# Performance work log

Measured on AMD Instinct MI355X. Metric: run time of the kernel, lower is better.

Reference implementation:

```python
import jax, jax.numpy as jnp
from jax import lax
import numpy as np

D_MODEL = 1024
BATCH = 4
SEQ = 8192
DEPTH = 4

GRID_W = 64
CTX_LEN = 256
MIX_WIDTH = D_MODEL
ATTN_WIDTH = MIX_WIDTH // 2
POOL_WIDTH = MIX_WIDTH // 4
CONV_WIDTH = MIX_WIDTH - ATTN_WIDTH - POOL_WIDTH
NOPE_DIM = 128
ROPE_DIM = 64
V_DIM = 128
MLA_HEADS = ATTN_WIDTH // V_DIM
Q_RANK = D_MODEL // 4
KV_RANK = D_MODEL // 8
QK_DIM = NOPE_DIM + ROPE_DIM
SOFTMAX_SCALE = QK_DIM ** -0.5
ROPE_THETA = 10000.0
POOL_WINDOWS = (2, 4, 8, 16)
POOL_GROUPS = len(POOL_WINDOWS)
POOL_CH = POOL_WIDTH // POOL_GROUPS
CONV_K = 3
D_FF = ((8 * D_MODEL // 3 + 127) // 128) * 128
Q_BLOCK = 128
EPS = 1e-6
IN_SIZES = (Q_RANK, KV_RANK, ROPE_DIM, POOL_WIDTH, CONV_WIDTH, CONV_WIDTH, CONV_WIDTH)
IN_WIDTH = sum(IN_SIZES)
IN_SPLITS = tuple(int(s) for s in np.cumsum(IN_SIZES)[:-1])


def rmsnorm(x, g):
    xf = x.astype(jnp.float32)
    y = xf * lax.rsqrt(jnp.mean(xf * xf, axis=-1, keepdims=True) + EPS)
    return (y * g.astype(jnp.float32)).astype(x.dtype)


def adaln(cvec, w, b):
    m = jax.nn.silu(cvec) @ w + b
    m = m.reshape(-1, 1, 6 * D_MODEL)
    return jnp.split(m, 6, axis=-1)


def axial_rope_tables(n_tokens):
    rows = n_tokens // GRID_W
    row = jnp.repeat(jnp.arange(rows), GRID_W).astype(jnp.float32)
    col = jnp.tile(jnp.arange(GRID_W), rows).astype(jnp.float32)
    n_freq = ROPE_DIM // 4
    inv = ROPE_THETA ** (-jnp.arange(n_freq, dtype=jnp.float32) / n_freq)
    ar = row[:, None] * inv
    ac = col[:, None] * inv
    ang = jnp.concatenate([ar, ar, ac, ac], axis=-1)
    return jnp.cos(ang), jnp.sin(ang)


def apply_axial_rope(x, cos, sin):
    n_freq = ROPE_DIM // 4
    xr = x.reshape(x.shape[:-1] + (2, 2, n_freq))
    rot = jnp.stack([-xr[..., 1, :], xr[..., 0, :]], axis=-2).reshape(x.shape)
    return x * cos.astype(x.dtype) + rot * sin.astype(x.dtype)


def dwconv3(u, w):
    up = jnp.pad(u, ((0, 0), (1, 1), (0, 0)))
    return up[:, :-2] * w[0] + up[:, 1:-1] * w[1] + up[:, 2:] * w[2]


def mixer_features(h, w_in, qc_g, kvc_g, w_q_up, w_kv_up, qn_g, qr_g, kn_g, kr_g, rope):
    b, n, _ = h.shape
    q_lat, kv_lat, k_rope, pool_in, gate_b, gate_c, conv_in = jnp.split(h @ w_in, IN_SPLITS, axis=-1)
    q = (rmsnorm(q_lat, qc_g) @ w_q_up).reshape(b, n, MLA_HEADS, QK_DIM)
    kv = (rmsnorm(kv_lat, kvc_g) @ w_kv_up).reshape(b, n, MLA_HEADS, NOPE_DIM + V_DIM)
    q_nope = rmsnorm(q[..., :NOPE_DIM], qn_g)
    q_rope = rmsnorm(q[..., NOPE_DIM:], qr_g)
    k_nope = rmsnorm(kv[..., :NOPE_DIM], kn_g)
    v = kv[..., NOPE_DIM:]
    k_rope = rmsnorm(k_rope, kr_g)
    if rope is not None:
        cos, sin = rope
        q_rope = apply_axial_rope(q_rope, cos[:, None, :], sin[:, None, :])
        k_rope = apply_axial_rope(k_rope, cos, sin)
    attn_in = (q_nope * SOFTMAX_SCALE, q_rope * SOFTMAX_SCALE, k_nope, k_rope, v)
    return attn_in, (pool_in, gate_b, gate_c, conv_in)


def attend(q_nope, q_rope, k_nope, k_rope, v):
    s = jnp.einsum('bqhd,bkhd->bhqk', q_nope, k_nope) + jnp.einsum('bqhr,bkr->bhqk', q_rope, k_rope)
    p = jax.nn.softmax(s.astype(jnp.float32), axis=-1).astype(v.dtype)
    o = jnp.einsum('bhqk,bkhd->bqhd', p, v)
    return o.reshape(o.shape[0], o.shape[1], ATTN_WIDTH)


def blocked_attention(q_nope, q_rope, k_nope, k_rope, v):
    b, n = q_nope.shape[:2]
    nblk = n // Q_BLOCK
    qn = q_nope.reshape(b, nblk, Q_BLOCK, MLA_HEADS, NOPE_DIM).swapaxes(0, 1)
    qr = q_rope.reshape(b, nblk, Q_BLOCK, MLA_HEADS, ROPE_DIM).swapaxes(0, 1)
    o = lax.map(lambda qs: attend(qs[0], qs[1], k_nope, k_rope, v), (qn, qr))
    return o.swapaxes(0, 1).reshape(b, n, ATTN_WIDTH)


def multiscale_pool(p, w, scale):
    b, n, _ = p.shape
    cs = jnp.pad(jnp.cumsum(p.astype(jnp.float32), axis=1), ((0, 0), (1, 0), (0, 0)))
    t = jnp.arange(n)
    means = []
    for g, win in enumerate(POOL_WINDOWS):
        lo = jnp.clip(t - win // 2, 0, n)
        hi = jnp.clip(t + win // 2, 0, n)
        csg = cs[..., g * POOL_CH:(g + 1) * POOL_CH]
        total = jnp.take(csg, hi, axis=1) - jnp.take(csg, lo, axis=1)
        means.append(total / (hi - lo).astype(jnp.float32)[None, :, None])
    pooled = jnp.stack(means, axis=2).astype(p.dtype)
    diff = pooled - p.reshape(b, n, POOL_GROUPS, POOL_CH)
    y = jnp.einsum('bngc,gcd->bngd', diff, w).reshape(b, n, POOL_WIDTH)
    return y * scale


def mixer_output(attn, other, pool_w, pool_scale, sconv_w, w_o):
    pool_in, gate_b, gate_c, conv_in = other
    pool_out = multiscale_pool(pool_in, pool_w, pool_scale)
    conv_out = gate_b * dwconv3(gate_c * conv_in, sconv_w)
    return jnp.concatenate([attn, pool_out, conv_out], axis=-1) @ w_o


def conv_ffn(h, w_up, w_conv, w_down):
    g, u = jnp.split(h @ w_up, 2, axis=-1)
    return (jax.nn.silu(dwconv3(g, w_conv)) * u) @ w_down


def setup_inputs(seed: int = 0) -> dict:
    key = jax.random.key(seed)
    ks = jax.random.split(key, 24)

    def nrm(k, shape, s):
        return jax.random.normal(k, shape, jnp.float32) * s

    def gain(k, shape):
        return 1.0 + 0.1 * jax.random.normal(k, shape, jnp.float32)

    return {
        'x': nrm(ks[0], (BATCH, SEQ, D_MODEL), 1.0),
        'c': nrm(ks[1], (BATCH, D_MODEL), 1.0),
        'ctx': nrm(ks[2], (BATCH, CTX_LEN, D_MODEL), 1.0),
        'c_ctx': nrm(ks[3], (D_MODEL,), 1.0),
        'ada_w': nrm(ks[4], (DEPTH, D_MODEL, 6 * D_MODEL), 0.5 * D_MODEL ** -0.5),
        'ada_b': nrm(ks[5], (DEPTH, 6 * D_MODEL), 0.02),
        'norm1_g': gain(ks[6], (DEPTH, D_MODEL)),
        'norm2_g': gain(ks[7], (DEPTH, D_MODEL)),
        'w_in': nrm(ks[8], (DEPTH, D_MODEL, IN_WIDTH), D_MODEL ** -0.5),
        'qc_g': gain(ks[9], (DEPTH, Q_RANK)),
        'kvc_g': gain(ks[10], (DEPTH, KV_RANK)),
        'w_q_up': nrm(ks[11], (DEPTH, Q_RANK, MLA_HEADS * QK_DIM), Q_RANK ** -0.5),
        'w_kv_up': nrm(ks[12], (DEPTH, KV_RANK, MLA_HEADS * (NOPE_DIM + V_DIM)), KV_RANK ** -0.5),
        'qn_g': gain(ks[13], (DEPTH, NOPE_DIM)),
        'qr_g': gain(ks[14], (DEPTH, ROPE_DIM)),
        'kn_g': gain(ks[15], (DEPTH, NOPE_DIM)),
        'kr_g': gain(ks[16], (DEPTH, ROPE_DIM)),
        'pool_w': nrm(ks[17], (DEPTH, POOL_GROUPS, POOL_CH, POOL_CH), POOL_CH ** -0.5),
        'pool_scale': gain(ks[18], (DEPTH, POOL_WIDTH)),
        'sconv_w': nrm(ks[19], (DEPTH, CONV_K, CONV_WIDTH), CONV_K ** -0.5),
        'w_o': nrm(ks[20], (DEPTH, MIX_WIDTH, D_MODEL), MIX_WIDTH ** -0.5),
        'ff_up': nrm(ks[21], (DEPTH, D_MODEL, 2 * D_FF), D_MODEL ** -0.5),
        'ff_conv': nrm(ks[22], (DEPTH, CONV_K, D_FF), CONV_K ** -0.5),
        'ff_down': nrm(ks[23], (DEPTH, D_FF, D_MODEL), D_FF ** -0.5),
    }


def reference(x, c, ctx, c_ctx, ada_w, ada_b, norm1_g, norm2_g, w_in, qc_g, kvc_g, w_q_up, w_kv_up,
              qn_g, qr_g, kn_g, kr_g, pool_w, pool_scale, sconv_w, w_o, ff_up, ff_conv, ff_down):
    n = x.shape[1]
    rope = axial_rope_tables(n)
    for i in range(DEPTH):
        feat_w = (w_in[i], qc_g[i], kvc_g[i], w_q_up[i], w_kv_up[i], qn_g[i], qr_g[i], kn_g[i], kr_g[i])
        out_w = (pool_w[i], pool_scale[i], sconv_w[i], w_o[i])
        ffn_w = (ff_up[i], ff_conv[i], ff_down[i])
        sh1x, sc1x, g1x, sh2x, sc2x, g2x = adaln(c, ada_w[i], ada_b[i])
        sh1c, sc1c, g1c, sh2c, sc2c, g2c = adaln(c_ctx, ada_w[i], ada_b[i])

        hx = rmsnorm(x, norm1_g[i]) * (1 + sc1x) + sh1x
        hc = rmsnorm(ctx, norm1_g[i]) * (1 + sc1c) + sh1c
        (qn_x, qr_x, kn_x, kr_x, v_x), rest_x = mixer_features(hx, *feat_w, rope)
        (qn_c, qr_c, kn_c, kr_c, v_c), rest_c = mixer_features(hc, *feat_w, None)

        k_nope = jnp.concatenate([kn_x, kn_c], axis=1)
        k_rope = jnp.concatenate([kr_x, kr_c], axis=1)
        v = jnp.concatenate([v_x, v_c], axis=1)
        attn_x = blocked_attention(qn_x, qr_x, k_nope, k_rope, v)
        x = x + g1x * mixer_output(attn_x, rest_x, *out_w)
        x = x + g2x * conv_ffn(rmsnorm(x, norm2_g[i]) * (1 + sc2x) + sh2x, *ffn_w)

        if i < DEPTH - 1:
            attn_c = attend(qn_c, qr_c, kn_c, kr_c, v_c)
            ctx = ctx + g1c * mixer_output(attn_c, rest_c, *out_w)
            ctx = ctx + g2c * conv_ffn(rmsnorm(ctx, norm2_g[i]) * (1 + sc2c) + sh2c, *ffn_w)
    return x
```

## Files before the change

### kernel.hip

```cpp
#include <hip/hip_runtime.h>
#include <hip/hip_cooperative_groups.h>
#include <cstdio>
#include <cstdint>
namespace cg = cooperative_groups;

constexpr int DM = 1024, NB = 4, SEQ = 8192, DEPTH = 4, CTXL = 256;
constexpr int TLAT = NB * SEQ, TCTX = NB * CTXL, TT = TLAT + TCTX;
constexpr int INW = 1472, INP = 1536, QRK = 256, KVRK = 128, NHEAD = 4, DQK = 192, DFF = 2816;
constexpr float EPSN = 1e-6f;
__device__ __forceinline__ int tidx() { int t = (int)__builtin_amdgcn_workitem_id_x(); asm volatile("" : "+v"(t)); return t; }
namespace pg8 {
#define PG8_LAS __attribute__((address_space(3)))
typedef unsigned short bf16_t;
typedef short bf16x8 __attribute__((ext_vector_type(8)));
typedef float f32x4 __attribute__((ext_vector_type(4)));
typedef unsigned u32x4 __attribute__((ext_vector_type(4)));
constexpr int BM = 256, BK = 64, HALF = 128, HTB = HALF * BK * 2  , STAGE_BYTES = 8 * HTB, NXCD = 8, WGM = 8;

__host__ __device__ __forceinline__ int lds_byte(int r, int c) { const int st = (r >> 4) * 2 + (c >> 5), rr = r & 15, cc = c & 31, ob = rr * 64 + cc * 2; return st * 1024 + (ob ^ (((ob >> 9) & 1) << 5)); }
__host__ __device__ __forceinline__ void stage_rc(int b, int& R, int& C) { const int st = b / 1024, sb = b % 1024, swz = sb ^ (((sb >> 9) & 1) << 5); R = (st >> 1) * 16 + swz / 64; C = (st & 1) * 32 + (swz % 64) / 2; }
__host__ __device__ __forceinline__ int perm32(int rho) { const int n = rho >> 4, i = rho & 15; return 8 * (i >> 2) + 4 * n + (i & 3); }

struct Unit { int pm, pn, ks; };
struct Gemm { const bf16_t* A; const bf16_t* Bt; int M, N, K, ld; };

struct StaticOrder {
    int nM, nN, nwg, G, c;
    __host__ __device__ void init(int M, int N, int G_, int c_) { nM = M / BM; nN = N / BM; nwg = nM * nN; G = G_; c = c_; }
    int nsplit = 1, pm0 = 0;
    __host__ __device__ bool next(int i, Unit& u) const {
        if (nsplit > 1) { const long Ls = (long)i * G + c; if (Ls >= (long)nwg * nsplit) return false; const int t = (int)(Ls / nsplit); u.ks = (int)(Ls % nsplit); u.pn = t % nN; u.pm = pm0 + t / nN; return true; }
        const long L = (long)i * G + c; if (L >= nwg) return false;
        int wgid = (int)L; { const int q = nwg / NXCD, r = nwg % NXCD, xcd = wgid % NXCD, off = wgid / NXCD; wgid = (xcd < r ? xcd * (q + 1) : r * (q + 1) + (xcd - r) * q) + off; }
        const int nig = WGM * nN, gid = wgid / nig, fm = gid * WGM, gsz = (nM - fm) < WGM ? (nM - fm) : WGM;
        u.pm = fm + ((wgid % nig) % gsz); u.pn = (wgid % nig) / gsz; u.ks = 0; return true;
    }
    __device__ __forceinline__ void a_ready(const Unit&) const {}
    __device__ __forceinline__ void done(const Unit&) const {}
};

__device__ __forceinline__ unsigned cvt_pk_bf16(float lo, float hi) { unsigned r; asm volatile("v_cvt_pk_bf16_f32 %0, %1, %2" : "=v"(r) : "v"(lo), "v"(hi)); return r; }
template <class Epi, class Sched, bool ALIGN_EPI = false, bool SP2 = false>
__device__ __forceinline__ void gemm_phase(PG8_LAS unsigned char* lds, const Gemm g, const Sched& S, const Epi& E) {
    const int tid = tidx(), wid = __builtin_amdgcn_readfirstlane(tid >> 6), lane = tid & 63, wr = wid >> 2, wc = wid & 3, fr = lane & 15, fq = lane >> 4;
    const int K = g.K, nt = K / BK;
    unsigned voffA[2], voffB[2];
#pragma unroll
    for (int i = 0; i < 2; ++i) { int R, C; stage_rc(tid * 16 + i * 8192, R, C); const int Rb = Epi::PERM ? ((R & ~31) + perm32(R & 31)) : R;
        voffA[i] = (unsigned)(R * g.ld + C) * 2u; voffB[i] = (unsigned)(Rb * g.ld + C) * 2u; }
    const size_t kstep = (size_t)(BK * 2);
    const size_t hstep = (size_t)HALF * g.ld * 2, kslice = (size_t)K * 2;
    const size_t tstep = 2 * hstep;
    const unsigned ldsw = (unsigned)wid * 1024u;
    const int aoff = lds_byte(wr * 64 + fr, fq * 8), boff = lds_byte(wc * 32 + fr, fq * 8);
#define PG8_SA(b, h) (((b) * 2 + (h)) * HTB)
#define PG8_SB(b, h) ((4 + (b) * 2 + (h)) * HTB)
#define PG8_STAGE(bufoff, gbase, voff) do { _Pragma("unroll") for (int _i = 0; _i < 2; ++_i) \
        __builtin_amdgcn_global_load_lds((const unsigned*)((const char*)(gbase) + (voff)[_i]), (PG8_LAS unsigned*)(lds + (bufoff) + ldsw + _i * 8192), 16, 0, 0); } while (0)
#define PG8_LDA(dst, b, h) do { _Pragma("unroll") for (int m = 0; m < 4; ++m) _Pragma("unroll") for (int k = 0; k < 2; ++k) dst[m][k] = *(const PG8_LAS bf16x8*)(lds + PG8_SA(b, h) + aoff + m * 2048 + k * 1024); } while (0)
#define PG8_LDB(dst, b, h) do { _Pragma("unroll") for (int n = 0; n < 2; ++n) _Pragma("unroll") for (int k = 0; k < 2; ++k) dst[n][k] = *(const PG8_LAS bf16x8*)(lds + PG8_SB(b, h) + boff + n * 2048 + k * 1024); } while (0)
#define PG8_MMA(ai, bj, At, Bt) do { __builtin_amdgcn_s_setprio(1); _Pragma("unroll") for (int m = 0; m < 4; ++m) _Pragma("unroll") for (int n = 0; n < 2; ++n) _Pragma("unroll") for (int k = 0; k < 2; ++k) \
        acc[ai][bj][m][n] = __builtin_amdgcn_mfma_f32_16x16x32_bf16(Bt[n][k], At[m][k], acc[ai][bj][m][n], 0, 0, 0); __builtin_amdgcn_s_setprio(0); } while (0)
#define PG8_WAIT_V(n) asm volatile("s_waitcnt vmcnt(" #n ")" ::: "memory")
#define PG8_WAIT_L(n) asm volatile("s_waitcnt lgkmcnt(" #n ")" ::: "memory")
// ... 281 lines not shown
#pragma unroll
    for (int d0 = 0; d0 < 4; ++d0) Ow[(long)orow * LDO + d0 * 32 + r32] = f2bf16(o[d0][r] * rli[r]); }
#undef KROW
#undef SLOAD
#undef SWRITE
#undef SWAIT
#undef RESC
}
#undef SBAR
#undef KSWZ
}
#define LAS __attribute__((address_space(3)))
typedef unsigned short bf16;
typedef unsigned v4u __attribute__((ext_vector_type(4)));
typedef unsigned v2u __attribute__((ext_vector_type(2)));
typedef float f32x4 __attribute__((ext_vector_type(4)));
constexpr size_t MiB = 1u << 20;
constexpr size_t WS_MOD = 0, WS_ROPE = 1 * MiB, WS_XC = 2 * MiB, WS_W = 6 * MiB, WS_H = 96 * MiB, WS_Y = 162 * MiB, WS_QL = 261 * MiB, WS_KVL = 278 * MiB,
                 WS_Q = 287 * MiB, WS_KV = 337 * MiB, WS_KR = 403 * MiB, WS_MIX = 408 * MiB, WS_EDGE = 408 * MiB, WS_HID = 162 * MiB, WS_END = 506 * MiB;
constexpr size_t WO_IN = 0, WO_Q = WO_IN + (size_t)INP * DM, WO_KV = WO_Q + (size_t)768 * QRK, WO_O = WO_KV + (size_t)1024 * KVRK, WO_UP = WO_O + (size_t)DM * DM,
                 WO_DN = WO_UP + (size_t)2 * DFF * DM, W_LAYER = WO_DN + (size_t)DM * DFF;
static_assert(WS_W + W_LAYER * 2 * DEPTH <= WS_H && WS_H + (size_t)TT * DM * 2 <= WS_Y && WS_Y + (size_t)TT * INP * 2 <= WS_QL && WS_QL + (size_t)TT * QRK * 2 <= WS_KVL &&
              WS_KVL + (size_t)TT * KVRK * 2 <= WS_Q && WS_Q + (size_t)TT * 768 * 2 <= WS_KV && WS_KV + (size_t)TT * 1024 * 2 <= WS_KR && WS_KR + (size_t)TT * 64 * 2 <= WS_MIX &&
              WS_MIX + (size_t)TT * DM * 2 <= 474 * MiB && WS_EDGE + (size_t)3 * (TT / 64) * 2 * DFF * 4 <= 474 * MiB && WS_HID + (size_t)TT * DFF * 2 <= WS_KR, "d_ws map");
constexpr size_t WS_PART_WO = 344 * MiB;
constexpr size_t WS_PART_DN = 408 * MiB;
constexpr size_t WS_X1A = 376 * MiB, WS_X1B = 474 * MiB;
constexpr int X1_SPLIT = 16384;
static_assert(WS_PART_WO >= WS_HID + (size_t)TT * DFF * 2 && WS_PART_WO + (size_t)8 * TCTX * DM * 4 <= WS_X1A && WS_X1A + (size_t)X1_SPLIT * DM * 2 <= WS_MIX &&
              WS_PART_DN + (size_t)11 * TCTX * DM * 4 <= 474 * MiB && WS_X1B + (size_t)(TLAT - X1_SPLIT) * DM * 2 <= WS_END, "slabs and x1 map");
constexpr size_t EDGE_N = (size_t)(TT / 64) * 2 * DFF;
constexpr int LDS_BYTES = 163840, LDS_ST_OFF = LDS_BYTES - 64;
constexpr size_t WS_BAR = WS_ROPE + 512 * 1024;
constexpr int NPH = 1 + 9 * DEPTH;
static_assert(att::ATTN_LDS <= LDS_ST_OFF, "attention LDS map below the barrier words");

__device__ __forceinline__ unsigned f2bf(float f) { unsigned u = __builtin_bit_cast(unsigned, f); return (u + 0x7fffu + ((u >> 16) & 1u)) >> 16; }
__device__ __forceinline__ unsigned pk2(float lo, float hi) { typedef float f32x2_c __attribute__((ext_vector_type(2))); typedef __bf16 bf16x2_c __attribute__((ext_vector_type(2)));
    const f32x2_c v = {lo, hi}; const bf16x2_c b = __builtin_convertvector(v, bf16x2_c); return __builtin_bit_cast(unsigned, b); }
__device__ __forceinline__ float bflo(unsigned w) { return __builtin_bit_cast(float, w << 16); }
__device__ __forceinline__ float bfhi(unsigned w) { return __builtin_bit_cast(float, w & 0xffff0000u); }
__device__ __forceinline__ float wave_sum(float v) {
    v += __builtin_bit_cast(float, __builtin_amdgcn_update_dpp(0, __builtin_bit_cast(int, v), 0xB1, 0xF, 0xF, true));
    v += __builtin_bit_cast(float, __builtin_amdgcn_update_dpp(0, __builtin_bit_cast(int, v), 0x4E, 0xF, 0xF, true));
    v += __builtin_bit_cast(float, __builtin_amdgcn_update_dpp(0, __builtin_bit_cast(int, v), 0x141, 0xF, 0xF, true));
    v += __builtin_bit_cast(float, __builtin_amdgcn_update_dpp(0, __builtin_bit_cast(int, v), 0x140, 0xF, 0xF, true));
    const float r0 = __builtin_bit_cast(float, __builtin_amdgcn_readlane(__builtin_bit_cast(int, v), 0)), r1 = __builtin_bit_cast(float, __builtin_amdgcn_readlane(__builtin_bit_cast(int, v), 16));
    const float r2 = __builtin_bit_cast(float, __builtin_amdgcn_readlane(__builtin_bit_cast(int, v), 32)), r3 = __builtin_bit_cast(float, __builtin_amdgcn_readlane(__builtin_bit_cast(int, v), 48));
    v = (r0 + r1) + (r2 + r3);
    return v;
}
#define LDS_WAIT() asm volatile("s_waitcnt lgkmcnt(0)" ::: "memory")

#define XB_TMO      128
#define XB_XCNT(j)  (256  + 64 * (j))
#define XB_XSUB(j)  (1280 + 64 * (j))
#define XB_XGEN(j)  (2304 + 64 * (j))
#define XB_TOP      3328
#define XB_TOPGEN   3392
#define XCD_BAR_WORDS 3456
#define XB_SPIN_CAP (1u << 18)

__device__ __forceinline__ unsigned xb_ld(unsigned* p)              { return __hip_atomic_load(p, __ATOMIC_RELAXED, __HIP_MEMORY_SCOPE_AGENT); }
__device__ __forceinline__ unsigned xb_add(unsigned* p, unsigned v) { return __hip_atomic_fetch_add(p, v, __ATOMIC_RELAXED, __HIP_MEMORY_SCOPE_AGENT); }
__device__ __forceinline__ unsigned xb_xcc_id() { return (unsigned)__builtin_amdgcn_s_getreg((3 << 11) | 20) & 0xFu; }
#define XB_SPIN(cond, bar) do { unsigned _sp = 0; while (cond) { __builtin_amdgcn_s_sleep(1); \
    if ((++_sp & 255u) == 0u) { if (xb_ld(&(bar)[XB_TMO])) break; if (_sp > XB_SPIN_CAP) { atomicAdd(&(bar)[XB_TMO], 1u); break; } } } } while (0)
// ... 323 lines not shown
        }
    }
    if (nrows_main < nrows) {
        const float* sc = modL + 4 * 6144 + ch_sc * 1024; const float* sh = modL + 4 * 6144 + ch_sh * 1024;
        for (int r = TLAT + gw; r < nrows; r += NGW) {
            f32x4 v[4], pp_[4][11];
#pragma unroll
            for (int jj = 0; jj < 4; ++jj) { const int cidx = 4 * lane + 256 * jj; v[jj] = *(const f32x4*)(xctx + (size_t)(r - TLAT) * DM + cidx);
#pragma unroll
                for (int s = 0; s < 11; ++s) { const int se = s < nsplit ? s : nsplit - 1; pp_[jj][s] = *(const f32x4*)(P + ((size_t)se * TCTX + (r - TLAT)) * DM + cidx); } }
            float ss = 0.f;
#pragma unroll
            for (int jj = 0; jj < 4; ++jj) { const int cidx = 4 * lane + 256 * jj; f32x4 a = (f32x4){0.f, 0.f, 0.f, 0.f};
#pragma unroll
                for (int s = 0; s < 11; ++s) a += pp_[jj][s] * (s < nsplit ? 1.f : 0.f);
                v[jj] += *(const f32x4*)(pgate + cidx) * a; *(f32x4*)(xctx + (size_t)(r - TLAT) * DM + cidx) = v[jj];
                ss += (v[jj].x * v[jj].x + v[jj].y * v[jj].y) + (v[jj].z * v[jj].z + v[jj].w * v[jj].w); }
            ss = wave_sum(ss); const float rs = 1.0f / sqrtf(ss * (1.0f / DM) + EPSN);
#pragma unroll
            for (int jj = 0; jj < 4; ++jj) { const int cidx = 4 * lane + 256 * jj; const f32x4 gmv = *(const f32x4*)(gvec + cidx) * (*(const f32x4*)(sc + cidx) + 1.0f);
                const f32x4 o = v[jj] * rs * gmv + *(const f32x4*)(sh + cidx); v2u w; w.x = pk2(o.x, o.y); w.y = pk2(o.z, o.w);
                *(v2u*)(H + (size_t)r * DM + cidx) = w; }
        }
    }
}

__device__ __forceinline__ float rope_lane(float v, int n, int lane, const float* rope) {
    const int axis = lane >> 5, half = (lane >> 4) & 1, f = lane & 15; const int pos = axis ? (n & 63) : (n >> 6);
    const float c = rope[(pos * 16 + f) * 2], s = rope[(pos * 16 + f) * 2 + 1];
    const float partner = __shfl_xor(v, 16);
    return half ? v * c + partner * s : v * c - partner * s;
}

__global__ void __launch_bounds__(512) mega(Params p) {
    extern __shared__ __attribute__((aligned(16))) unsigned char lds[];
    cg::grid_group grid = cg::this_grid();
    CParams* pp = (CParams*)__builtin_amdgcn_kernarg_segment_ptr();
    const int ph_lo = pp->ph_lo, ph_hi = pp->ph_hi;
    { const int t0 = tidx(); volatile LAS unsigned* bar_st0 = (volatile LAS unsigned*)((LAS unsigned char*)lds + LDS_ST_OFF); unsigned* barw0 = (unsigned*)(pp->ws + WS_BAR);
      if (t0 < 2) bar_st0[t0] = 0u;
      if (blockIdx.x == 0) for (int i = t0; i < XCD_BAR_WORDS; i += 512) barw0[i] = 0u;
      __syncthreads(); }
    for (int ph = ph_lo; ph < ph_hi; ++ph) {
        asm volatile("" : "+s"(pp));
#define p (*pp)
        const int G = gridDim.x, bx = blockIdx.x;
        const int vcu = (G % 8 == 0) ? (bx % 8) * (G / 8) + bx / 8 : bx;
#define DEF_TID const int tid = tidx(), lane = tid & 63, wave = __builtin_amdgcn_readfirstlane(tid >> 6); const int gw = bx * 8 + wave, NGW = G * 8; (void)tid; (void)lane; (void)gw; (void)NGW;
        unsigned char* ws = p.ws;
        float* mod = (float*)(ws + WS_MOD); float* rope = (float*)(ws + WS_ROPE); float* XC = (float*)(ws + WS_XC);
        bf16* Wb = (bf16*)(ws + WS_W); bf16* H = (bf16*)(ws + WS_H); bf16* Y = (bf16*)(ws + WS_Y); bf16* QL = (bf16*)(ws + WS_QL); bf16* KVL = (bf16*)(ws + WS_KVL);
        bf16* Q = (bf16*)(ws + WS_Q); bf16* KV = (bf16*)(ws + WS_KV); bf16* KR = (bf16*)(ws + WS_KR); bf16* MIX = (bf16*)(ws + WS_MIX); bf16* HID = (bf16*)(ws + WS_HID);
        float* GE = (float*)(ws + WS_EDGE); float* PE = GE + EDGE_N; float* UE = PE + EDGE_N;
        float* out = p.out; float* PART_WO = (float*)(ws + WS_PART_WO); float* PART_DN = (float*)(ws + WS_PART_DN); bf16* X1A = (bf16*)(ws + WS_X1A); bf16* X1B = (bf16*)(ws + WS_X1B);

        if (ph == 0) { { DEF_TID
            LAS float* sv = (LAS float*)lds; LAS float* red = (LAS float*)(lds + 20480);
            for (int i = tid; i < 5 * 1024; i += 512) { const float v = i < 4096 ? p.in[1][i] : p.in[3][i - 4096]; sv[i] = v / (1.f + __expf(-v)); }
            __syncthreads();
            for (int it = bx; it < DEPTH * 96; it += G) {
                const int i = it / 96, nb = it % 96; const float* Wp = p.in[4] + (size_t)i * 1024 * 6144 + nb * 64 + lane;
                float a0 = 0.f, a1 = 0.f, a2 = 0.f, a3 = 0.f, a4 = 0.f;
#pragma unroll 8
                for (int kk = 0; kk < 128; ++kk) { const int k = wave * 128 + kk; const float w = Wp[(size_t)k * 6144];
                    a0 += sv[k] * w; a1 += sv[1024 + k] * w; a2 += sv[2048 + k] * w; a3 += sv[3072 + k] * w; a4 += sv[4096 + k] * w; }
                red[(wave * 5 + 0) * 64 + lane] = a0; red[(wave * 5 + 1) * 64 + lane] = a1; red[(wave * 5 + 2) * 64 + lane] = a2; red[(wave * 5 + 3) * 64 + lane] = a3; red[(wave * 5 + 4) * 64 + lane] = a4;
                __syncthreads();
                if (tid < 320) { const int j = tid >> 6, l = tid & 63; float s = 0.f;
#pragma unroll
                    for (int w = 0; w < 8; ++w) s += red[(w * 5 + j) * 64 + l];
                    mod[((size_t)i * 5 + j) * 6144 + nb * 64 + l] = s + p.in[5][(size_t)i * 6144 + nb * 64 + l]; }
                __syncthreads();
            }
            { const int gt = bx * 512 + tid;
              if (gt < 2048) { const int pos = gt >> 4, f = gt & 15; const float inv = exp2f(-(float)f * (13.287712379549449f / 16.f)); const float ang = (float)pos * inv;
                  const float rev = ang * 0.15915494309189535f; const float fr = rev - rintf(rev);
                  rope[gt * 2] = __builtin_amdgcn_cosf(fr); rope[gt * 2 + 1] = __builtin_amdgcn_sinf(fr); }
              for (int i = gt; i < TCTX * DM / 4; i += G * 512) ((f32x4*)XC)[i] = ((const f32x4*)p.in[2])[i];
              unsigned zz = 0u; asm volatile("" : "+v"(zz));
              for (int i = gt; i < DEPTH * 8192; i += G * 512) { const int l = i >> 13, r = i & 8191;
                  *(v4u*)(Wb + (size_t)l * W_LAYER + WO_IN + (size_t)INW * DM + (size_t)r * 8) = (v4u){zz, zz, zz, zz}; } }
            LAS float* scr = (LAS float*)(lds + 32768 + wave * 8448);
            for (int it = gw; it < DEPTH * 5632; it += NGW) {
                const int l = it / 5632; int r = it % 5632; bf16* WL = Wb + (size_t)l * W_LAYER;
                if (r < 736) { const int kb = r / 46, nb = r % 46; tr_item(p.in[8] + (size_t)l * DM * INW, INW, kb * 64, nb * 32, WL + WO_IN, DM, nb * 32, scr, lane, false, nullptr, nullptr); continue; } r -= 736;
                if (r < 96) { const int kb = r / 24, nb = r % 24; tr_item(p.in[11] + (size_t)l * QRK * 768, 768, kb * 64, nb * 32, WL + WO_Q, QRK, nb * 32, scr, lane, false, nullptr, nullptr); continue; } r -= 96;
                if (r < 64) { const int kb = r / 32, nb = r % 32; tr_item(p.in[12] + (size_t)l * KVRK * 1024, 1024, kb * 64, nb * 32, WL + WO_KV, KVRK, nb * 32, scr, lane, false, nullptr, nullptr); continue; } r -= 64;
                if (r < 512) { const int kb = r / 32, nb = r % 32; const bool fold = (kb >= 8 && kb < 12); const int g = kb - 8;
                    tr_item(p.in[20] + (size_t)l * DM * DM, DM, kb * 64, nb * 32, WL + WO_O, DM, nb * 32, scr, lane, fold, p.in[17] + (size_t)l * 16384 + (fold ? g * 4096 : 0), p.in[18] + (size_t)l * 256 + (fold ? g * 64 : 0)); continue; } r -= 512;
                if (r < 2816) { const int kb = r / 176, nb = r % 176; const int n0 = nb * 32, half = n0 >= DFF ? 1 : 0, ch = n0 - half * DFF; const int drow = 256 * (ch >> 7) + 128 * half + (ch & 127);
                    tr_item(p.in[21] + (size_t)l * DM * 2 * DFF, 2 * DFF, kb * 64, n0, WL + WO_UP, DM, drow, scr, lane, false, nullptr, nullptr); continue; } r -= 2816;
                { const int kb = r / 32, nb = r % 32; tr_item(p.in[23] + (size_t)l * DFF * DM, DM, kb * 64, nb * 32, WL + WO_DN, DFF, nb * 32, scr, lane, false, nullptr, nullptr); }
            }
        } } else {
            const int L = (ph - 1) / 9, k9 = (ph - 1) % 9, k = k9 < 4 ? k9 : (k9 < 8 ? k9 + 1 : 10);
            const bf16* WL = Wb + (size_t)L * W_LAYER;
            const float* modL = mod + (size_t)L * 5 * 6144;
            const float* xlat = (L == 0) ? p.in[0] : out; const float* xctx = XC;
            const int Mact = (L == DEPTH - 1) ? TLAT : TT;
            if (k == 0) { DEF_TID
                norm_mod_pass(xlat, XC, p.in[6] + L * DM, modL, 0, 1, H, TT, gw, NGW, lane, nullptr, nullptr, PART_DN, (L > 0) ? DFF / 256 : 0, modL - 5 * 6144 + 4 * 6144 + 5 * 1024);
            } else if (k == 2) { DEF_TID
                const float* scw = p.in[19] + L * 3 * 256;
                const int ch = 4 * lane, grp = lane >> 4, hw = 1 << grp;
                const f32x4 cw0 = *(const f32x4*)(scw + ch), cw1 = *(const f32x4*)(scw + 256 + ch), cw2 = *(const f32x4*)(scw + 512 + ch);
                for (int t0 = gw * 4; t0 < TT; t0 += NGW * 4)
                for (int ti = 0; ti < 4; ++ti) { const int t = t0 + ti;
                    const bf16* y = Y + (size_t)t * INP; const bool lat = t < TLAT; const int n = lat ? (t & (SEQ - 1)) : ((t - TLAT) & (CTXL - 1)); const int len = lat ? SEQ : CTXL;
                    const bool hp = n > 0, hn = n < len - 1; const long op = hp ? -(long)INP : 0, on = hn ? (long)INP : 0; const float fp = hp ? 1.f : 0.f, fn = hn ? 1.f : 0.f;
                    const v2u gb = *(const v2u*)(y + 704 + ch), c1 = *(const v2u*)(y + 960 + ch), i1 = *(const v2u*)(y + 1216 + ch);
                    const v2u c0 = *(const v2u*)(y + op + 960 + ch), i0 = *(const v2u*)(y + op + 1216 + ch), c2 = *(const v2u*)(y + on + 960 + ch), i2 = *(const v2u*)(y + on + 1216 + ch);
                    v2u pv[16]; float pw[16];
#pragma unroll
                    for (int d = -8; d < 8; ++d) { const int s = n + d; const bool ok = d >= -hw && d < hw && s >= 0 && s < len; pw[d + 8] = ok ? 1.f : 0.f;
                        pv[d + 8] = *(const v2u*)(y + (ok ? (long)d * INP : 0) + 448 + ch); }
                    { const f32x4 w0 = cw0 * fp, w2 = cw2 * fn;
                      const float o0 = bflo(gb.x) * (w0.x * bflo(c0.x) * bflo(i0.x) + cw1.x * bflo(c1.x) * bflo(i1.x) + w2.x * bflo(c2.x) * bflo(i2.x));
                      const float o1 = bfhi(gb.x) * (w0.y * bfhi(c0.x) * bfhi(i0.x) + cw1.y * bfhi(c1.x) * bfhi(i1.x) + w2.y * bfhi(c2.x) * bfhi(i2.x));
                      const float o2 = bflo(gb.y) * (w0.z * bflo(c0.y) * bflo(i0.y) + cw1.z * bflo(c1.y) * bflo(i1.y) + w2.z * bflo(c2.y) * bflo(i2.y));
                      const float o3 = bfhi(gb.y) * (w0.w * bfhi(c0.y) * bfhi(i0.y) + cw1.w * bfhi(c1.y) * bfhi(i1.y) + w2.w * bfhi(c2.y) * bfhi(i2.y));
                      v2u w; w.x = pk2(o0, o1); w.y = pk2(o2, o3); *(v2u*)(MIX + (size_t)t * DM + 768 + ch) = w; }
                    { float s0 = 0.f, s1 = 0.f, s2 = 0.f, s3 = 0.f;
#pragma unroll
                      for (int j = 0; j < 16; ++j) { s0 += pw[j] * bflo(pv[j].x); s1 += pw[j] * bfhi(pv[j].x); s2 += pw[j] * bflo(pv[j].y); s3 += pw[j] * bfhi(pv[j].y); }
                      const int lo = (n - hw) > 0 ? (n - hw) : 0, hi = (n + hw) < len ? (n + hw) : len; const float icnt = 1.0f / (float)(hi - lo);
                      const v2u pc = pv[8];
                      v2u w; w.x = pk2(s0 * icnt - bflo(pc.x), s1 * icnt - bfhi(pc.x)); w.y = pk2(s2 * icnt - bflo(pc.y), s3 * icnt - bfhi(pc.y)); *(v2u*)(MIX + (size_t)t * DM + 512 + ch) = w; }
                }
            } else if (k == 4) { DEF_TID
                const float* kn_g = p.in[15] + L * 128; const int hh = lane >> 4, dd = (lane & 15) * 8;
                const f32x4 kga = *(const f32x4*)(kn_g + dd), kgb = *(const f32x4*)(kn_g + dd + 4);
                for (int t0 = gw * 4; t0 < TT; t0 += NGW * 4) {
                    v4u rk[4];
#pragma unroll
                    for (int ti = 0; ti < 4; ++ti) rk[ti] = *(const v4u*)(KV + (size_t)(t0 + ti) * 1024 + hh * 256 + dd);
#pragma unroll
                    for (int ti = 0; ti < 4; ++ti) {
                        const float f0 = bflo(rk[ti].x), f1 = bfhi(rk[ti].x), f2 = bflo(rk[ti].y), f3 = bfhi(rk[ti].y), f4 = bflo(rk[ti].z), f5 = bfhi(rk[ti].z), f6 = bflo(rk[ti].w), f7 = bfhi(rk[ti].w);
                        float ss = ((f0 * f0 + f1 * f1) + (f2 * f2 + f3 * f3)) + ((f4 * f4 + f5 * f5) + (f6 * f6 + f7 * f7));
                        ss += __builtin_bit_cast(float, __builtin_amdgcn_update_dpp(0, __builtin_bit_cast(int, ss), 0xB1, 0xF, 0xF, true));
                        ss += __builtin_bit_cast(float, __builtin_amdgcn_update_dpp(0, __builtin_bit_cast(int, ss), 0x4E, 0xF, 0xF, true));
                        ss += __builtin_bit_cast(float, __builtin_amdgcn_update_dpp(0, __builtin_bit_cast(int, ss), 0x141, 0xF, 0xF, true));
                        ss += __builtin_bit_cast(float, __builtin_amdgcn_update_dpp(0, __builtin_bit_cast(int, ss), 0x140, 0xF, 0xF, true));
                        const float rs = 1.0f / sqrtf(ss * (1.0f / 128) + EPSN);
                        v4u w; w.x = pk2(f0 * rs * kga.x, f1 * rs * kga.y); w.y = pk2(f2 * rs * kga.z, f3 * rs * kga.w); w.z = pk2(f4 * rs * kgb.x, f5 * rs * kgb.y); w.w = pk2(f6 * rs * kgb.z, f7 * rs * kgb.w);
                        *(v4u*)(KV + (size_t)(t0 + ti) * 1024 + hh * 256 + dd) = w; }
                }
            } else if (k == 5) {
                const int NU = 512 + (L < DEPTH - 1 ? 16 : 0);
                for (int u = vcu; u < NU; u += G) {
                    int b, h, row0, lat0, nlat, ctx0, seq;
                    if (u < 512) { const int bh = u >> 5, qb = u & 31; b = bh >> 2; h = bh & 3; row0 = b * SEQ + qb * 256; lat0 = b * SEQ; nlat = SEQ; ctx0 = TLAT + b * CTXL; seq = SEQ + CTXL; }
                    else { const int j = u - 512; b = j >> 2; h = j & 3; row0 = TLAT + b * CTXL; lat0 = 0; nlat = 0; ctx0 = TLAT + b * CTXL; seq = CTXL; }
                    att::attn_unit(Q + (size_t)row0 * 768 + h * DQK, KV + h * 256, KR, MIX + (size_t)row0 * DM + h * 128, lat0, nlat, ctx0, seq, (char*)lds,
                                   p.in[13] + L * 128, p.in[14] + L * 64, rope, u < 512 ? (u & 31) * 256 : -1);
                    __syncthreads();
                }
            } else if (k == 7) { DEF_TID
                norm_mod_pass(out, XC, p.in[7] + L * DM, modL, 3, 4, H, Mact, gw, NGW, lane, X1A, X1B, PART_WO, (L < DEPTH - 1) ? DM / 128 : 0, modL + 4 * 6144 + 2 * 1024);
            } else {
                if (k == 10) {
                    const int tid = tidx(); const float* cw = p.in[22] + (size_t)L * 3 * DFF;
                    for (int gi2 = 0; gi2 < ((L < DEPTH - 1) ? 2 : 1); ++gi2) {
                        pg8::StaticOrder S2; if (gi2 == 0) S2.init(TLAT, DM, G, bx); else { S2.init(TCTX, DM, G, bx); S2.nsplit = DFF / 256; S2.pm0 = TLAT / 256; }
                        pg8::Unit u2;
                        for (int ui = 0; S2.next(ui, u2); ++ui)
                            for (int i = tid; i < 8 * (DFF / 4); i += 512) {
                                const int c = (i % (DFF / 4)) * 4, be = u2.pm * 8 + i / (DFF / 4), blk = be >> 1, e = be & 1; const int r = blk * 64 + (e ? 63 : 0);
                                f32x4 conv = *(const f32x4*)(PE + (size_t)be * DFF + c);
                                if (e == 0) { const bool start = r < TLAT ? ((r & (SEQ - 1)) == 0) : (((r - TLAT) & (CTXL - 1)) == 0);
                                    if (!start) conv += *(const f32x4*)(cw + c) * *(const f32x4*)(GE + ((size_t)(blk - 1) * 2 + 1) * DFF + c); }
                                else { const int r1 = r + 1; const bool end = r1 < TLAT ? ((r1 & (SEQ - 1)) == 0) : (((r1 - TLAT) & (CTXL - 1)) == 0);
                                    if (!end) conv += *(const f32x4*)(cw + 2 * DFF + c) * *(const f32x4*)(GE + ((size_t)(blk + 1) * 2) * DFF + c); }
                                const f32x4 uu = *(const f32x4*)(UE + (size_t)be * DFF + c);
                                v2u w; w.x = pk2(conv.x * __builtin_amdgcn_rcpf(1.f + __expf(-conv.x)) * uu.x, conv.y * __builtin_amdgcn_rcpf(1.f + __expf(-conv.y)) * uu.y);
                                w.y = pk2(conv.z * __builtin_amdgcn_rcpf(1.f + __expf(-conv.z)) * uu.z, conv.w * __builtin_amdgcn_rcpf(1.f + __expf(-conv.w)) * uu.w);
                                *(v2u*)(HID + (size_t)r * DFF + c) = w;
                            }
                    }
                    asm volatile("s_waitcnt vmcnt(0)" ::: "memory"); __syncthreads();
                }
                const bool split_ctx = (k == 6 || k == 10) && L < DEPTH - 1;
                const int ng = (k == 3 || split_ctx) ? 2 : 1;
                for (int gi = 0; gi < ng; ++gi) {
                    pg8::Gemm g; pg8::EpiAll E; E.a1 = nullptr; E.a2 = nullptr; E.a3 = nullptr; E.a4 = nullptr; E.ldc = 0; E.x1a = X1A; E.x1b = X1B; int nsplit = 1, pm0 = 0;
                    if (k == 1)      { g = pg8::Gemm{H, WL + WO_IN, TT, INP, DM, DM};      E.mode = 5; E.a0 = ws; E.a1 = p.in[9] + L * QRK; E.a2 = p.in[10] + L * KVRK; E.a3 = p.in[16] + L * 64; }
                    else if (k == 3 && gi == 0) { g = pg8::Gemm{QL, WL + WO_Q, TT, 768, QRK, QRK};   E.mode = 0; E.a0 = Q; E.ldc = 768; }
                    else if (k == 3) { g = pg8::Gemm{KVL, WL + WO_KV, TT, 1024, KVRK, KVRK}; E.mode = 4; E.a0 = KV; E.a1 = p.in[15] + L * 128; }
                    else if (k == 6 && gi == 0) { g = pg8::Gemm{MIX, WL + WO_O, TLAT, DM, DM, DM};    E.mode = 1; E.ldc = 2; E.a0 = xlat; E.a1 = XC; E.a2 = out; E.a3 = XC; E.a4 = modL + 2 * 1024; }
                    else if (k == 6) { g = pg8::Gemm{MIX, WL + WO_O, TCTX, DM, 128, DM}; nsplit = DM / 128; pm0 = TLAT / 256; E.mode = 3; E.a0 = nullptr; E.a3 = PART_WO; }
                    else if (k == 8) { g = pg8::Gemm{H, WL + WO_UP, Mact, 2 * DFF, DM, DM}; E.mode = 2; E.a0 = HID; E.a1 = p.in[22] + (size_t)L * 3 * DFF; E.a2 = GE; }
                    else if (gi == 0) { g = pg8::Gemm{HID, WL + WO_DN, TLAT, DM, DFF, DFF};  E.mode = 1; E.ldc = 1; E.a0 = out; E.a1 = XC; E.a2 = out; E.a3 = XC; E.a4 = modL + 5 * 1024; }
                    else             { g = pg8::Gemm{HID, WL + WO_DN, TCTX, DM, 256, DFF}; nsplit = DFF / 256; pm0 = TLAT / 256; E.mode = 3; E.a0 = nullptr; E.a3 = PART_DN; }
                    pg8::StaticOrder S; S.init(g.M, g.N, G, bx); S.nsplit = nsplit; S.pm0 = pm0;
                    pg8::gemm_phase<pg8::EpiAll, pg8::StaticOrder, true, true>((LAS unsigned char*)lds, g, S, E);
                }
            }
        }
        if (ph + 1 < ph_hi) {
            volatile LAS unsigned* bar_st = (volatile LAS unsigned*)((LAS unsigned char*)lds + LDS_ST_OFF); unsigned* barw = (unsigned*)(pp->ws + WS_BAR);
            if (ph == ph_lo) { grid.sync(); (void)xcd_barrier_post(barw, bar_st); }
            else { XcdBarrier xb; xb.bar = barw; xb.x = xb_xcc_id(); xb.st = bar_st; xcd_barrier(xb); } }
#undef p
    }
}

extern "C" void kernel_launch(void* const* d_in, const int* in_sizes, int n_in, void* d_out, int out_size, void* d_ws, size_t ws_size, hipStream_t stream) {
    static int grid = 0;
    if (grid == 0) {
        if (n_in != 24 || in_sizes[0] != TLAT * DM || out_size != TLAT * DM || ws_size < WS_END) { fprintf(stderr, "kernel_launch: unexpected shapes (n_in %d, ws %zu)\n", n_in, ws_size); grid = -1; return; }
        int dev = 0, cus = 0, per_cu = 0;
        hipGetDevice(&dev); hipDeviceGetAttribute(&cus, hipDeviceAttributeMultiprocessorCount, dev);
        if (hipFuncSetAttribute((const void*)mega, hipFuncAttributeMaxDynamicSharedMemorySize, LDS_BYTES) != hipSuccess) { fprintf(stderr, "kernel_launch: hipFuncSetAttribute failed\n"); grid = -1; return; }
        if (hipOccupancyMaxActiveBlocksPerMultiprocessor(&per_cu, (const void*)mega, 512, LDS_BYTES) != hipSuccess || per_cu < 1) { fprintf(stderr, "kernel_launch: occupancy query says %d\n", per_cu); per_cu = 1; }
        (void)hipGetLastError();
        grid = cus;
    }
    if (grid < 0) return;
    Params p{};
    for (int i = 0; i < 24; ++i) p.in[i] = (const float*)d_in[i];
    p.out = (float*)d_out; p.ws = (unsigned char*)d_ws;
    p.ph_lo = 0; p.ph_hi = NPH;
    void* args[] = {&p};
    hipError_t e = hipLaunchCooperativeKernel((const void*)mega, dim3(grid), dim3(512), args, LDS_BYTES, stream);
    if (e != hipSuccess) fprintf(stderr, "cooperative launch failed: %s (grid %d)\n", hipGetErrorString(e), grid);
}
```

Baseline: 7.471 ms.

## Overlap context input GEMM with latent token prep and split HID edge fixup phase

Measured after the change: 7.399 ms. No clear change (-1.0%).

```diff
diff --git a/kernel.hip b/kernel.hip
--- a/kernel.hip
+++ b/kernel.hip
@@ -29,7 +29,7 @@
     __host__ __device__ void init(int M, int N, int G_, int c_) { nM = M / BM; nN = N / BM; nwg = nM * nN; G = G_; c = c_; }
     int nsplit = 1, pm0 = 0;
     __host__ __device__ bool next(int i, Unit& u) const {
-        if (nsplit > 1) { const long Ls = (long)i * G + c; if (Ls >= (long)nwg * nsplit) return false; const int t = (int)(Ls / nsplit); u.ks = (int)(Ls % nsplit); u.pn = t % nN; u.pm = pm0 + t / nN; return true; }
+        if (nsplit > 1 || pm0 > 0) { const long Ls = (long)i * G + c; if (Ls >= (long)nwg * nsplit) return false; const int t = (int)(Ls / nsplit); u.ks = (int)(Ls % nsplit); u.pn = t % nN; u.pm = pm0 + t / nN; return true; }
         const long L = (long)i * G + c; if (L >= nwg) return false;
         int wgid = (int)L; { const int q = nwg / NXCD, r = nwg % NXCD, xcd = wgid % NXCD, off = wgid / NXCD; wgid = (xcd < r ? xcd * (q + 1) : r * (q + 1) + (xcd - r) * q) + off; }
         const int nig = WGM * nN, gid = wgid / nig, fm = gid * WGM, gsz = (nM - fm) < WGM ? (nM - fm) : WGM;
@@ -377,7 +377,8 @@
 constexpr size_t EDGE_N = (size_t)(TT / 64) * 2 * DFF;
 constexpr int LDS_BYTES = 163840, LDS_ST_OFF = LDS_BYTES - 64;
 constexpr size_t WS_BAR = WS_ROPE + 512 * 1024;
-constexpr int NPH = 1 + 9 * DEPTH;
+constexpr int NPH = 1 + 10 * DEPTH;
+constexpr int NCTXU = (TCTX / 256) * (INP / 256);
 static_assert(att::ATTN_LDS <= LDS_ST_OFF, "attention LDS map below the barrier words");
 
 __device__ __forceinline__ unsigned f2bf(float f) { unsigned u = __builtin_bit_cast(unsigned, f); return (u + 0x7fffu + ((u >> 16) & 1u)) >> 16; }
@@ -767,6 +768,35 @@
     return half ? v * c + partner * s : v * c - partner * s;
 }
 
+__device__ __forceinline__ void prep_tokens(const bf16* Y, bf16* MIX, const float* scw, int tb, int te, int wi, int ws_, int lane) {
+    int inp_ = INP; asm volatile("" : "+s"(inp_));
+    const int ch = 4 * lane, grp = lane >> 4, hw = 1 << grp;
+    const f32x4 cw0 = *(const f32x4*)(scw + ch), cw1 = *(const f32x4*)(scw + 256 + ch), cw2 = *(const f32x4*)(scw + 512 + ch);
+    for (int t0 = tb + wi * 4; t0 < te; t0 += ws_ * 4)
+    for (int ti = 0; ti < 4; ++ti) { const int t = t0 + ti;
+        const bf16* y = Y + (size_t)t * INP; const bool lat = t < TLAT; const int n = lat ? (t & (SEQ - 1)) : ((t - TLAT) & (CTXL - 1)); const int len = lat ? SEQ : CTXL;
+        const bool hp = n > 0, hn = n < len - 1; const long op = hp ? -(long)inp_ : 0, on = hn ? (long)inp_ : 0; const float fp = hp ? 1.f : 0.f, fn = hn ? 1.f : 0.f;
+        const v2u gb = *(const v2u*)(y + 704 + ch), c1 = *(const v2u*)(y + 960 + ch), i1 = *(const v2u*)(y + 1216 + ch);
+        const v2u c0 = *(const v2u*)(y + op + 960 + ch), i0 = *(const v2u*)(y + op + 1216 + ch), c2 = *(const v2u*)(y + on + 960 + ch), i2 = *(const v2u*)(y + on + 1216 + ch);
+        v2u pv[16]; float pw[16];
+#pragma unroll
+        for (int d = -8; d < 8; ++d) { const int s = n + d; const bool ok = d >= -hw && d < hw && s >= 0 && s < len; pw[d + 8] = ok ? 1.f : 0.f;
+            pv[d + 8] = *(const v2u*)(y + (ok ? (long)d * inp_ : 0) + 448 + ch); }
+        { const f32x4 w0 = cw0 * fp, w2 = cw2 * fn;
+          const float o0 = bflo(gb.x) * (w0.x * bflo(c0.x) * bflo(i0.x) + cw1.x * bflo(c1.x) * bflo(i1.x) + w2.x * bflo(c2.x) * bflo(i2.x));
+          const float o1 = bfhi(gb.x) * (w0.y * bfhi(c0.x) * bfhi(i0.x) + cw1.y * bfhi(c1.x) * bfhi(i1.x) + w2.y * bfhi(c2.x) * bfhi(i2.x));
+          const float o2 = bflo(gb.y) * (w0.z * bflo(c0.y) * bflo(i0.y) + cw1.z * bflo(c1.y) * bflo(i1.y) + w2.z * bflo(c2.y) * bflo(i2.y));
+          const float o3 = bfhi(gb.y) * (w0.w * bfhi(c0.y) * bfhi(i0.y) + cw1.w * bfhi(c1.y) * bfhi(i1.y) + w2.w * bfhi(c2.y) * bfhi(i2.y));
+          v2u w; w.x = pk2(o0, o1); w.y = pk2(o2, o3); *(v2u*)(MIX + (size_t)t * DM + 768 + ch) = w; }
+        { float s0 = 0.f, s1 = 0.f, s2 = 0.f, s3 = 0.f;
+#pragma unroll
+          for (int j = 0; j < 16; ++j) { s0 += pw[j] * bflo(pv[j].x); s1 += pw[j] * bfhi(pv[j].x); s2 += pw[j] * bflo(pv[j].y); s3 += pw[j] * bfhi(pv[j].y); }
+          const int lo = (n - hw) > 0 ? (n - hw) : 0, hi = (n + hw) < len ? (n + hw) : len; const float icnt = 1.0f / (float)(hi - lo);
+          const v2u pc = pv[8];
+          v2u w; w.x = pk2(s0 * icnt - bflo(pc.x), s1 * icnt - bfhi(pc.x)); w.y = pk2(s2 * icnt - bflo(pc.y), s3 * icnt - bfhi(pc.y)); *(v2u*)(MIX + (size_t)t * DM + 512 + ch) = w; }
+    }
+}
+
 __global__ void __launch_bounds__(512) mega(Params p) {
     extern __shared__ __attribute__((aligned(16))) unsigned char lds[];
     cg::grid_group grid = cg::this_grid();
@@ -828,40 +858,15 @@
                 { const int kb = r / 32, nb = r % 32; tr_item(p.in[23] + (size_t)l * DFF * DM, DM, kb * 64, nb * 32, WL + WO_DN, DFF, nb * 32, scr, lane, false, nullptr, nullptr); }
             }
         } } else {
-            const int L = (ph - 1) / 9, k9 = (ph - 1) % 9, k = k9 < 4 ? k9 : (k9 < 8 ? k9 + 1 : 10);
+            const int L = (ph - 1) / 10, k10 = (ph - 1) % 10, k = k10 < 4 ? k10 : k10 + 1;
             const bf16* WL = Wb + (size_t)L * W_LAYER;
             const float* modL = mod + (size_t)L * 5 * 6144;
             const float* xlat = (L == 0) ? p.in[0] : out; const float* xctx = XC;
             const int Mact = (L == DEPTH - 1) ? TLAT : TT;
             if (k == 0) { DEF_TID
                 norm_mod_pass(xlat, XC, p.in[6] + L * DM, modL, 0, 1, H, TT, gw, NGW, lane, nullptr, nullptr, PART_DN, (L > 0) ? DFF / 256 : 0, modL - 5 * 6144 + 4 * 6144 + 5 * 1024);
-            } else if (k == 2) { DEF_TID
-                const float* scw = p.in[19] + L * 3 * 256;
-                const int ch = 4 * lane, grp = lane >> 4, hw = 1 << grp;
-                const f32x4 cw0 = *(const f32x4*)(scw + ch), cw1 = *(const f32x4*)(scw + 256 + ch), cw2 = *(const f32x4*)(scw + 512 + ch);
-                for (int t0 = gw * 4; t0 < TT; t0 += NGW * 4)
-                for (int ti = 0; ti < 4; ++ti) { const int t = t0 + ti;
-                    const bf16* y = Y + (size_t)t * INP; const bool lat = t < TLAT; const int n = lat ? (t & (SEQ - 1)) : ((t - TLAT) & (CTXL - 1)); const int len = lat ? SEQ : CTXL;
-                    const bool hp = n > 0, hn = n < len - 1; const long op = hp ? -(long)INP : 0, on = hn ? (long)INP : 0; const float fp = hp ? 1.f : 0.f, fn = hn ? 1.f : 0.f;
-                    const v2u gb = *(const v2u*)(y + 704 + ch), c1 = *(const v2u*)(y + 960 + ch), i1 = *(const v2u*)(y + 1216 + ch);
-                    const v2u c0 = *(const v2u*)(y + op + 960 + ch), i0 = *(const v2u*)(y + op + 1216 + ch), c2 = *(const v2u*)(y + on + 960 + ch), i2 = *(const v2u*)(y + on + 1216 + ch);
-                    v2u pv[16]; float pw[16];
-#pragma unroll
-                    for (int d = -8; d < 8; ++d) { const int s = n + d; const bool ok = d >= -hw && d < hw && s >= 0 && s < len; pw[d + 8] = ok ? 1.f : 0.f;
-                        pv[d + 8] = *(const v2u*)(y + (ok ? (long)d * INP : 0) + 448 + ch); }
-                    { const f32x4 w0 = cw0 * fp, w2 = cw2 * fn;
-                      const float o0 = bflo(gb.x) * (w0.x * bflo(c0.x) * bflo(i0.x) + cw1.x * bflo(c1.x) * bflo(i1.x) + w2.x * bflo(c2.x) * bflo(i2.x));
-                      const float o1 = bfhi(gb.x) * (w0.y * bfhi(c0.x) * bfhi(i0.x) + cw1.y * bfhi(c1.x) * bfhi(i1.x) + w2.y * bfhi(c2.x) * bfhi(i2.x));
-                      const float o2 = bflo(gb.y) * (w0.z * bflo(c0.y) * bflo(i0.y) + cw1.z * bflo(c1.y) * bflo(i1.y) + w2.z * bflo(c2.y) * bflo(i2.y));
-                      const float o3 = bfhi(gb.y) * (w0.w * bfhi(c0.y) * bfhi(i0.y) + cw1.w * bfhi(c1.y) * bfhi(i1.y) + w2.w * bfhi(c2.y) * bfhi(i2.y));
-                      v2u w; w.x = pk2(o0, o1); w.y = pk2(o2, o3); *(v2u*)(MIX + (size_t)t * DM + 768 + ch) = w; }
-                    { float s0 = 0.f, s1 = 0.f, s2 = 0.f, s3 = 0.f;
-#pragma unroll
-                      for (int j = 0; j < 16; ++j) { s0 += pw[j] * bflo(pv[j].x); s1 += pw[j] * bfhi(pv[j].x); s2 += pw[j] * bflo(pv[j].y); s3 += pw[j] * bfhi(pv[j].y); }
-                      const int lo = (n - hw) > 0 ? (n - hw) : 0, hi = (n + hw) < len ? (n + hw) : len; const float icnt = 1.0f / (float)(hi - lo);
-                      const v2u pc = pv[8];
-                      v2u w; w.x = pk2(s0 * icnt - bflo(pc.x), s1 * icnt - bfhi(pc.x)); w.y = pk2(s2 * icnt - bflo(pc.y), s3 * icnt - bfhi(pc.y)); *(v2u*)(MIX + (size_t)t * DM + 512 + ch) = w; }
-                }
+            } else if (k == 2 && bx >= NCTXU) { DEF_TID
+                prep_tokens(Y, MIX, p.in[19] + L * 3 * 256, 0, TLAT, (bx - NCTXU) * 8 + wave, (G - NCTXU) * 8, lane);
             } else if (k == 4) { DEF_TID
                 const float* kn_g = p.in[15] + L * 128; const int hh = lane >> 4, dd = (lane & 15) * 8;
                 const f32x4 kga = *(const f32x4*)(kn_g + dd), kgb = *(const f32x4*)(kn_g + dd + 4);
@@ -893,33 +898,26 @@
                 }
             } else if (k == 7) { DEF_TID
                 norm_mod_pass(out, XC, p.in[7] + L * DM, modL, 3, 4, H, Mact, gw, NGW, lane, X1A, X1B, PART_WO, (L < DEPTH - 1) ? DM / 128 : 0, modL + 4 * 6144 + 2 * 1024);
+            } else if (k == 9) { DEF_TID
+                const float* cw = p.in[22] + (size_t)L * 3 * DFF; const int nblk = Mact / 64;
+                for (int i = bx * 512 + tid; i < nblk * 2 * (DFF / 4); i += G * 512) {
+                    const int c = (i % (DFF / 4)) * 4, be = i / (DFF / 4), blk = be >> 1, e = be & 1; const int r = blk * 64 + (e ? 63 : 0);
+                    f32x4 conv = *(const f32x4*)(PE + (size_t)be * DFF + c);
+                    if (e == 0) { const bool start = r < TLAT ? ((r & (SEQ - 1)) == 0) : (((r - TLAT) & (CTXL - 1)) == 0);
+                        if (!start) conv += *(const f32x4*)(cw + c) * *(const f32x4*)(GE + ((size_t)(blk - 1) * 2 + 1) * DFF + c); }
+                    else { const int r1 = r + 1; const bool end = r1 < TLAT ? ((r1 & (SEQ - 1)) == 0) : (((r1 - TLAT) & (CTXL - 1)) == 0);
+                        if (!end) conv += *(const f32x4*)(cw + 2 * DFF + c) * *(const f32x4*)(GE + ((size_t)(blk + 1) * 2) * DFF + c); }
+                    const f32x4 uu = *(const f32x4*)(UE + (size_t)be * DFF + c);
+                    v2u w; w.x = pk2(conv.x * __builtin_amdgcn_rcpf(1.f + __expf(-conv.x)) * uu.x, conv.y * __builtin_amdgcn_rcpf(1.f + __expf(-conv.y)) * uu.y);
+                    w.y = pk2(conv.z * __builtin_amdgcn_rcpf(1.f + __expf(-conv.z)) * uu.z, conv.w * __builtin_amdgcn_rcpf(1.f + __expf(-conv.w)) * uu.w);
+                    *(v2u*)(HID + (size_t)r * DFF + c) = w;
+                }
             } else {
-                if (k == 10) {
-                    const int tid = tidx(); const float* cw = p.in[22] + (size_t)L * 3 * DFF;
-                    for (int gi2 = 0; gi2 < ((L < DEPTH - 1) ? 2 : 1); ++gi2) {
-                        pg8::StaticOrder S2; if (gi2 == 0) S2.init(TLAT, DM, G, bx); else { S2.init(TCTX, DM, G, bx); S2.nsplit = DFF / 256; S2.pm0 = TLAT / 256; }
-                        pg8::Unit u2;
-                        for (int ui = 0; S2.next(ui, u2); ++ui)
-                            for (int i = tid; i < 8 * (DFF / 4); i += 512) {
-                                const int c = (i % (DFF / 4)) * 4, be = u2.pm * 8 + i / (DFF / 4), blk = be >> 1, e = be & 1; const int r = blk * 64 + (e ? 63 : 0);
-                                f32x4 conv = *(const f32x4*)(PE + (size_t)be * DFF + c);
-                                if (e == 0) { const bool start = r < TLAT ? ((r & (SEQ - 1)) == 0) : (((r - TLAT) & (CTXL - 1)) == 0);
-                                    if (!start) conv += *(const f32x4*)(cw + c) * *(const f32x4*)(GE + ((size_t)(blk - 1) * 2 + 1) * DFF + c); }
-                                else { const int r1 = r + 1; const bool end = r1 < TLAT ? ((r1 & (SEQ - 1)) == 0) : (((r1 - TLAT) & (CTXL - 1)) == 0);
-                                    if (!end) conv += *(const f32x4*)(cw + 2 * DFF + c) * *(const f32x4*)(GE + ((size_t)(blk + 1) * 2) * DFF + c); }
-                                const f32x4 uu = *(const f32x4*)(UE + (size_t)be * DFF + c);
-                                v2u w; w.x = pk2(conv.x * __builtin_amdgcn_rcpf(1.f + __expf(-conv.x)) * uu.x, conv.y * __builtin_amdgcn_rcpf(1.f + __expf(-conv.y)) * uu.y);
-                                w.y = pk2(conv.z * __builtin_amdgcn_rcpf(1.f + __expf(-conv.z)) * uu.z, conv.w * __builtin_amdgcn_rcpf(1.f + __expf(-conv.w)) * uu.w);
-                                *(v2u*)(HID + (size_t)r * DFF + c) = w;
-                            }
-                    }
-                    asm volatile("s_waitcnt vmcnt(0)" ::: "memory"); __syncthreads();
-                }
                 const bool split_ctx = (k == 6 || k == 10) && L < DEPTH - 1;
                 const int ng = (k == 3 || split_ctx) ? 2 : 1;
                 for (int gi = 0; gi < ng; ++gi) {
                     pg8::Gemm g; pg8::EpiAll E; E.a1 = nullptr; E.a2 = nullptr; E.a3 = nullptr; E.a4 = nullptr; E.ldc = 0; E.x1a = X1A; E.x1b = X1B; int nsplit = 1, pm0 = 0;
-                    if (k == 1)      { g = pg8::Gemm{H, WL + WO_IN, TT, INP, DM, DM};      E.mode = 5; E.a0 = ws; E.a1 = p.in[9] + L * QRK; E.a2 = p.in[10] + L * KVRK; E.a3 = p.in[16] + L * 64; }
+                    if (k == 1 || k == 2) { g = pg8::Gemm{H, WL + WO_IN, k == 1 ? TLAT : TCTX, INP, DM, DM}; if (k == 2) pm0 = TLAT / 256; E.mode = 5; E.a0 = ws; E.a1 = p.in[9] + L * QRK; E.a2 = p.in[10] + L * KVRK; E.a3 = p.in[16] + L * 64; }
                     else if (k == 3 && gi == 0) { g = pg8::Gemm{QL, WL + WO_Q, TT, 768, QRK, QRK};   E.mode = 0; E.a0 = Q; E.ldc = 768; }
                     else if (k == 3) { g = pg8::Gemm{KVL, WL + WO_KV, TT, 1024, KVRK, KVRK}; E.mode = 4; E.a0 = KV; E.a1 = p.in[15] + L * 128; }
                     else if (k == 6 && gi == 0) { g = pg8::Gemm{MIX, WL + WO_O, TLAT, DM, DM, DM};    E.mode = 1; E.ldc = 2; E.a0 = xlat; E.a1 = XC; E.a2 = out; E.a3 = XC; E.a4 = modL + 2 * 1024; }
@@ -930,6 +928,7 @@
                     pg8::StaticOrder S; S.init(g.M, g.N, G, bx); S.nsplit = nsplit; S.pm0 = pm0;
                     pg8::gemm_phase<pg8::EpiAll, pg8::StaticOrder, true, true>((LAS unsigned char*)lds, g, S, E);
                 }
+                if (k == 3) { DEF_TID prep_tokens(Y, MIX, p.in[19] + L * 3 * 256, TLAT, TT, gw, NGW, lane); }
             }
         }
         if (ph + 1 < ph_hi) {
```
